# Performance work log

Measured on AMD Instinct MI355X. Metric: run time of the kernel, lower is better.

Reference implementation:

```python
import jax, jax.numpy as jnp
from jax import lax
import numpy as np

D_MODEL = 1024
BATCH = 4
SEQ = 4096
DEPTH = 2
DEC_BATCH = 32
DEC_SEQ = 64
PAST_LEN = 1024

CHUNK = 64
N_META = 16
MIX_W = D_MODEL
CONV_W = MIX_W // 4
CONV_K = 3
MLA_HEADS = 8
QK_NOPE = 64
QK_ROPE = 32
V_DIM = 64
MLA_W = MLA_HEADS * V_DIM
Q_LORA = 256
KV_LORA = 128
RWKV_HEAD = 64
RWKV_W = MIX_W - CONV_W - MLA_W
RWKV_HEADS = RWKV_W // RWKV_HEAD
DECAY_LORA = 64
ICLR_LORA = 64
SHIFT_W = 3 * RWKV_W + DECAY_LORA + ICLR_LORA
IN_SPLITS = (CONV_W, CONV_W, CONV_W, CONV_W, Q_LORA, KV_LORA, QK_ROPE, MLA_W, SHIFT_W, RWKV_W)
IN_TOTAL = sum(IN_SPLITS)
IN_OFFSETS = tuple(np.cumsum(IN_SPLITS)[:-1].tolist())
RWKV_OFFSETS = (RWKV_W, 2 * RWKV_W, 3 * RWKV_W, 3 * RWKV_W + DECAY_LORA)
ROPE_BASE = 10000.0
RMS_EPS = 1e-6
GN_EPS = 64e-5
QBLOCK = 128
NEG = -1e30
FAR_CHUNK = 2 ** 30


def rmsnorm(x, g):
    xf = x.astype(jnp.float32)
    y = xf * lax.rsqrt(jnp.mean(xf * xf, axis=-1, keepdims=True) + RMS_EPS)
    return (y * g.astype(jnp.float32)).astype(x.dtype)


def rope(x, pos):
    half = x.shape[-1] // 2
    inv = ROPE_BASE ** (-jnp.arange(half, dtype=jnp.float32) * 2.0 / x.shape[-1])
    ang = pos.astype(jnp.float32)[:, None] * inv[None, :]
    cos = jnp.cos(ang)[None, :, None, :]
    sin = jnp.sin(ang)[None, :, None, :]
    xf = x.astype(jnp.float32)
    x1, x2 = xf[..., :half], xf[..., half:]
    return jnp.concatenate([x1 * cos - x2 * sin, x1 * sin + x2 * cos], axis=-1).astype(x.dtype)


def chunk_attention(q_nope, q_rope, k_nope, k_rope, v, q_chunk, k_chunk):
    scale = (QK_NOPE + QK_ROPE) ** -0.5

    def block(args):
        qn, qr, qc = args
        s = (jnp.einsum('bqhd,bkhd->bhqk', qn, k_nope).astype(jnp.float32)
             + jnp.einsum('bqhr,bkr->bhqk', qr, k_rope).astype(jnp.float32)) * scale
        vis = k_chunk[None, :] <= qc[:, None]
        s = jnp.where(vis[None, None], s, NEG)
        p = jax.nn.softmax(s, axis=-1).astype(v.dtype)
        return jnp.einsum('bhqk,bkhd->bqhd', p, v)

    b, sq = q_nope.shape[:2]
    if sq <= QBLOCK:
        return block((q_nope, q_rope, q_chunk))
    nb = -(-sq // QBLOCK)
    pad = nb * QBLOCK - sq

    def blocks(t):
        t = jnp.pad(t, ((0, 0), (0, pad), (0, 0), (0, 0)))
        return jnp.moveaxis(t.reshape(b, nb, QBLOCK, *t.shape[2:]), 1, 0)

    qc = jnp.pad(q_chunk, (0, pad), constant_values=FAR_CHUNK).reshape(nb, QBLOCK)
    out = lax.map(block, (blocks(q_nope), blocks(q_rope), qc))
    out = jnp.moveaxis(out, 0, 1).reshape(b, nb * QBLOCK, *out.shape[3:])
    return out[:, :sq]


def rwkv7_scan(r, w, k, v, kk, a, s0):
    def step(s, inp):
        r_t, w_t, k_t, v_t, kk_t, a_t = inp
        sa = jnp.einsum('bhvk,bhk->bhv', s, -kk_t)
        s = (s * w_t[:, :, None, :] + sa[..., None] * (kk_t * a_t)[:, :, None, :]
             + v_t[..., None] * k_t[:, :, None, :])
        return s, jnp.einsum('bhvk,bhk->bhv', s, r_t)

    xs = tuple(jnp.moveaxis(t, 1, 0) for t in (r, w, k, v, kk, a))
    s, ys = lax.scan(step, s0, xs)
    return jnp.moveaxis(ys, 0, 1), s


def hybrid_layer(x, pos, q_chunk, past_chunk, ckv_past, krope_past, conv_st, shift_st, wkv_st,
                 norm_g, w_in, conv_w, q_norm_g, w_uq, kv_norm_g, w_ukv, shift_mu,
                 decay_w0, decay_w2, iclr_a0, iclr_a2, key_kk, key_ka, bonus_rk,
                 lnx_w, lnx_b, w_out):
    b, t = x.shape[:2]
    h = rmsnorm(x, norm_g)
    z = h @ w_in
    xin, bg, cg, ga, cq, ckv, kr, gb, zc, gc = jnp.split(z, IN_OFFSETS, axis=-1)

    u = cg * xin
    u_ext = jnp.concatenate([conv_st.astype(u.dtype), u], axis=1)
    conv = sum(conv_w[j] * u_ext[:, j:j + t] for j in range(CONV_K))
    y_a = bg * conv * jax.nn.silu(ga)
    new_conv = u_ext[:, -(CONV_K - 1):]

    q = (rmsnorm(cq, q_norm_g) @ w_uq).reshape(b, t, MLA_HEADS, QK_NOPE + QK_ROPE)
    q_nope = q[..., :QK_NOPE]
    q_rope = rope(q[..., QK_NOPE:], pos)
    ckv_n = rmsnorm(ckv, kv_norm_g)
    kr_r = rope(kr[:, :, None, :], pos)[:, :, 0]
    ckv_all = jnp.concatenate([ckv_past.astype(ckv_n.dtype), ckv_n], axis=1)
    kr_all = jnp.concatenate([krope_past.astype(kr_r.dtype), kr_r], axis=1)
    sk = ckv_all.shape[1]
    kv = (ckv_all @ w_ukv).reshape(b, sk, MLA_HEADS, QK_NOPE + V_DIM)
    k_chunk = jnp.concatenate([past_chunk, q_chunk])
    o = chunk_attention(q_nope, q_rope, kv[..., :QK_NOPE], kr_all, kv[..., QK_NOPE:],
                        q_chunk, k_chunk)
    y_b = o.reshape(b, t, MLA_W) * jax.nn.silu(gb)

    prev = jnp.concatenate([shift_st[:, None].astype(zc.dtype), zc[:, :-1]], axis=1)
    zs = zc + (prev - zc) * shift_mu
    r, k, v, wl, al = jnp.split(zs, RWKV_OFFSETS, axis=-1)
    w_log = -jax.nn.softplus(-(decay_w0 + jnp.tanh(wl) @ decay_w2).astype(jnp.float32)) - 0.5
    decay = jnp.exp(-jnp.exp(w_log))
    a = jax.nn.sigmoid((iclr_a0 + al @ iclr_a2).astype(jnp.float32))
    heads = lambda m: m.astype(jnp.float32).reshape(b, t, RWKV_HEADS, RWKV_HEAD)
    per_head = lambda p: p.astype(jnp.float32).reshape(RWKV_HEADS, RWKV_HEAD)
    r, k, v, decay, a = heads(r), heads(k), heads(v), heads(decay), heads(a)
    kk = k * per_head(key_kk)
    kk = kk / jnp.maximum(jnp.sqrt(jnp.sum(kk * kk, axis=-1, keepdims=True)), 1e-12)
    k = k * (1.0 + (a - 1.0) * per_head(key_ka))
    ys, s_new = rwkv7_scan(r, decay, k, v, kk, a, wkv_st.astype(jnp.float32))
    mu = jnp.mean(ys, axis=-1, keepdims=True)
    var = jnp.mean(jnp.square(ys - mu), axis=-1, keepdims=True)
    yn = (ys - mu) * lax.rsqrt(var + GN_EPS) * per_head(lnx_w) + per_head(lnx_b)
    yn = yn + jnp.sum(r * k * per_head(bonus_rk), axis=-1, keepdims=True) * v
    y_c = yn.reshape(b, t, RWKV_W).astype(x.dtype) * jax.nn.silu(gc)
    new_shift = zc[:, -1]

    y = jnp.concatenate([y_a, y_b, y_c], axis=-1) @ w_out
    return x + y, ckv_n, kr_r, new_conv, new_shift, s_new.astype(wkv_st.dtype)


def setup_inputs(seed: int = 0) -> dict:
    key = jax.random.key(seed)
    ks = jax.random.split(key, 32)
    f32 = jnp.float32
    nrm = lambda kk, shape, s: jax.random.normal(kk, shape, f32) * s
    return {
        'x_prompt': nrm(ks[0], (BATCH, SEQ, D_MODEL), 1.0),
        'x_sample': nrm(ks[1], (DEC_BATCH, DEC_SEQ, D_MODEL), 1.0),
        'cache_ckv': nrm(ks[2], (DEPTH, DEC_BATCH, PAST_LEN, KV_LORA), 1.0),
        'cache_krope': nrm(ks[3], (DEPTH, DEC_BATCH, PAST_LEN, QK_ROPE), 1.0),
        'state_conv': nrm(ks[4], (DEPTH, DEC_BATCH, CONV_K - 1, CONV_W), 1.0),
        'state_shift': nrm(ks[5], (DEPTH, DEC_BATCH, SHIFT_W), 1.0),
        'state_wkv': nrm(ks[6], (DEPTH, DEC_BATCH, RWKV_HEADS, RWKV_HEAD, RWKV_HEAD), 0.5),
        'meta_tokens': nrm(ks[7], (N_META, D_MODEL), 1.0),
        'norm_g': 1.0 + nrm(ks[8], (DEPTH, D_MODEL), 0.02),
        'w_in': nrm(ks[9], (DEPTH, D_MODEL, IN_TOTAL), D_MODEL ** -0.5),
        'conv_w': nrm(ks[10], (DEPTH, CONV_K, CONV_W), CONV_K ** -0.5),
        'q_norm_g': 1.0 + nrm(ks[11], (DEPTH, Q_LORA), 0.02),
        'w_uq': nrm(ks[12], (DEPTH, Q_LORA, MLA_HEADS * (QK_NOPE + QK_ROPE)), Q_LORA ** -0.5),
        'kv_norm_g': 1.0 + nrm(ks[13], (DEPTH, KV_LORA), 0.02),
        'w_ukv': nrm(ks[14], (DEPTH, KV_LORA, MLA_HEADS * (QK_NOPE + V_DIM)), KV_LORA ** -0.5),
        'shift_mu': jax.random.uniform(ks[15], (DEPTH, SHIFT_W), f32),
        'decay_w0': -1.0 + nrm(ks[16], (DEPTH, RWKV_W), 0.5),
        'decay_w2': nrm(ks[17], (DEPTH, DECAY_LORA, RWKV_W), 0.1 * DECAY_LORA ** -0.5),
        'iclr_a0': nrm(ks[18], (DEPTH, RWKV_W), 0.1),
        'iclr_a2': nrm(ks[19], (DEPTH, ICLR_LORA, RWKV_W), 0.1 * ICLR_LORA ** -0.5),
        'key_kk': 0.85 + nrm(ks[20], (DEPTH, RWKV_W), 0.05),
        'key_ka': 1.0 + nrm(ks[21], (DEPTH, RWKV_W), 0.05),
        'bonus_rk': nrm(ks[22], (DEPTH, RWKV_W), 0.1),
        'lnx_w': 1.0 + nrm(ks[23], (DEPTH, RWKV_W), 0.02),
        'lnx_b': nrm(ks[24], (DEPTH, RWKV_W), 0.02),
        'w_out': nrm(ks[25], (DEPTH, MIX_W, D_MODEL), (2.0 * DEPTH * MIX_W) ** -0.5),
        'final_g': 1.0 + nrm(ks[26], (D_MODEL,), 0.02),
    }


def stack_states(outs):
    return tuple(jnp.stack([o[i] for o in outs]) for i in range(5))


def reference(x_prompt, x_sample, cache_ckv, cache_krope, state_conv, state_shift, state_wkv,
              meta_tokens, norm_g, w_in, conv_w, q_norm_g, w_uq, kv_norm_g, w_ukv, shift_mu,
              decay_w0, decay_w2, iclr_a0, iclr_a2, key_kk, key_ka, bonus_rk, lnx_w, lnx_b,
              w_out, final_g):
    dt = x_prompt.dtype
    bp = x_prompt.shape[0]
    meta = jnp.broadcast_to(meta_tokens.astype(dt)[None], (bp, N_META, D_MODEL))
    hp = jnp.concatenate([meta, x_prompt], axis=1)
    tp = hp.shape[1]
    pos_p = jnp.arange(tp, dtype=jnp.int32)
    chunk_p = jnp.where(pos_p < N_META, -1, (pos_p - N_META) // CHUNK).astype(jnp.int32)
    past_chunk_p = jnp.zeros((0,), jnp.int32)
    ckv0 = jnp.zeros((bp, 0, KV_LORA), dt)
    kr0 = jnp.zeros((bp, 0, QK_ROPE), dt)
    conv0 = jnp.zeros((bp, CONV_K - 1, CONV_W), dt)
    shift0 = jnp.zeros((bp, SHIFT_W), dt)
    wkv0 = jnp.zeros((bp, RWKV_HEADS, RWKV_HEAD, RWKV_HEAD), dt)

    hs = x_sample
    ts = x_sample.shape[1]
    past = cache_ckv.shape[2]
    pos_s = past + jnp.arange(ts, dtype=jnp.int32)
    chunk_s = jnp.full((ts,), past // CHUNK, jnp.int32)
    past_chunk_s = jnp.arange(past, dtype=jnp.int32) // CHUNK

    outs_p, outs_s = [], []
    for l in range(DEPTH):
        lw = tuple(p[l] for p in (norm_g, w_in, conv_w, q_norm_g, w_uq, kv_norm_g, w_ukv,
                                   shift_mu, decay_w0, decay_w2, iclr_a0, iclr_a2, key_kk,
                                   key_ka, bonus_rk, lnx_w, lnx_b, w_out))
        hp, *st_p = hybrid_layer(hp, pos_p, chunk_p, past_chunk_p, ckv0, kr0, conv0, shift0,
                                 wkv0, *lw)
        hs, *st_s = hybrid_layer(hs, pos_s, chunk_s, past_chunk_s, cache_ckv[l], cache_krope[l],
                                 state_conv[l], state_shift[l], state_wkv[l], *lw)
        outs_p.append(st_p)
        outs_s.append(st_s)

    y_prompt = rmsnorm(hp[:, N_META:], final_g)
    y_sample = rmsnorm(hs, final_g)
    ckv_p, kr_p, conv_p, shift_p, wkv_p = stack_states(outs_p)
    ckv_s, kr_s, conv_s, shift_s, wkv_s = stack_states(outs_s)
    return (y_prompt, y_sample, ckv_p, kr_p, conv_p, shift_p, wkv_p,
            ckv_s, kr_s, conv_s, shift_s, wkv_s)
```

## Files before the change

kernel.hip:

```cpp
#include <hip/hip_runtime.h>
#include <cstdio>
#include <cstdint>
#include <type_traits>

typedef unsigned short bf16_t;
typedef short bf16x8 __attribute__((ext_vector_type(8)));
typedef float f32x4 __attribute__((ext_vector_type(4)));
typedef float f32x16 __attribute__((ext_vector_type(16)));
#define DEV __device__ __forceinline__
#define LAUNDER(x) asm volatile("" : "+v"(x))

constexpr int D = 1024;
constexpr int PT = 4112;
constexpr int NPR = 4 * PT;
constexpr int NSM = 32 * 64;
constexpr int NT = NPR + NSM;
constexpr int NTP = 18560;
constexpr int ZL = 1792;
constexpr int ZE = 1312;
constexpr int ZE_CQ = 0, ZE_CKV = 256, ZE_KR = 384, ZE_ZC = 416;
constexpr int ZL_XIN = 0, ZL_BG = 256, ZL_CG = 512, ZL_GA = 768, ZL_GB = 1024, ZL_GC = 1536;
constexpr int INP = 3200;
constexpr int KVR = 16512;
constexpr int NRW_P = 4 * 65 * 4;
// ... 392 lines not shown
  BLOAD(0)
  for (int h = 0; h < 8; ++h) {
    __syncthreads();
    {
      bf16_t* bd_ = Bs + brow * 136 + bcc;
      *(uint4*)(bd_) = bp0; *(uint4*)(bd_ + 16 * 136) = bp1; *(uint4*)(bd_ + 32 * 136) = bp2; *(uint4*)(bd_ + 48 * 136) = bp3;
      *(uint4*)(bd_ + 64 * 136) = bp4; *(uint4*)(bd_ + 80 * 136) = bp5; *(uint4*)(bd_ + 96 * 136) = bp6; *(uint4*)(bd_ + 112 * 136) = bp7;
    }
    __syncthreads();
    BLOAD(h < 7 ? h + 1 : 7)
    __builtin_amdgcn_sched_barrier(0);
    f32x16 acc[2][2];
#pragma unroll
    for (int i = 0; i < 2; ++i)
#pragma unroll
      for (int j = 0; j < 2; ++j) acc[i][j] = zero16();
    const bf16_t* as = At + (wr * 64 + l31) * 136 + hh * 8;
    const bf16_t* bs = Bs + (wc * 64 + l31) * 136 + hh * 8;
    if (wc == 0) {
#pragma unroll 2
      for (int ks = 0; ks < 8; ++ks) {
        const bf16x8 a0 = *(const bf16x8*)(as + ks * 16), a1 = *(const bf16x8*)(as + 32 * 136 + ks * 16);
        const bf16x8 b0 = *(const bf16x8*)(bs + ks * 16), b1 = *(const bf16x8*)(bs + 32 * 136 + ks * 16);
        acc[0][0] = mfma32(b0, a0, acc[0][0]); acc[0][1] = mfma32(b1, a0, acc[0][1]);
        acc[1][0] = mfma32(b0, a1, acc[1][0]); acc[1][1] = mfma32(b1, a1, acc[1][1]);
      }
#pragma unroll
      for (int i = 0; i < 2; ++i) {
        const int KRr = mt * 128 + wr * 64 + 32 * i + l31;
#pragma unroll
        for (int j = 0; j < 2; ++j)
#pragma unroll
          for (int G = 0; G < 4; ++G)
            *(uint2*)(p.Kn + ((size_t)KRr * 8 + h) * 64 + 32 * j + 8 * G + 4 * hh) = pk4(acc[i][j][4 * G], acc[i][j][4 * G + 1], acc[i][j][4 * G + 2], acc[i][j][4 * G + 3]);
      }
    } else {
#pragma unroll 2
      for (int ks = 0; ks < 8; ++ks) {
        const bf16x8 a0 = *(const bf16x8*)(as + ks * 16), a1 = *(const bf16x8*)(as + 32 * 136 + ks * 16);
        const bf16x8 b0 = *(const bf16x8*)(bs + ks * 16), b1 = *(const bf16x8*)(bs + 32 * 136 + ks * 16);
        acc[0][0] = mfma32(a0, b0, acc[0][0]); acc[0][1] = mfma32(a0, b1, acc[0][1]);
        acc[1][0] = mfma32(a1, b0, acc[1][0]); acc[1][1] = mfma32(a1, b1, acc[1][1]);
      }
#pragma unroll
      for (int j = 0; j < 2; ++j) {
        const int d = 32 * j + l31;
#pragma unroll
        for (int i = 0; i < 2; ++i)
#pragma unroll
          for (int G = 0; G < 4; ++G) {
            const int KRr = mt * 128 + wr * 64 + 32 * i + 16 * (G >> 1) + 8 * hh + 4 * (G & 1);
            *(uint2*)(p.Vt + ((size_t)h * 64 + d) * KVR + KRr) = pk4(acc[i][j][4 * G], acc[i][j][4 * G + 1], acc[i][j][4 * G + 2], acc[i][j][4 * G + 3]);
          }
      }
    }
  }
  __syncthreads();
#undef BLOAD
}
DEV void sample_prep_item(const Prm& p, int L, int it) {
  int tid = threadIdx.x; LAUNDER(tid);
  const int R = NPR + it * 128 + (tid >> 1);
  kv_prep_row(p, L, R, tid & 1, true, nullptr);
}
DEV void shift_item(const Prm& p, int L, int st) {
  int tid0 = threadIdx.x; LAUNDER(tid0);
  if (tid0 < 224) {
    const int R = st < 4 ? st * PT + (PT - 1) : NPR + (st - 4) * 64 + 63;
    const uint2 u = *(const uint2*)(p.zE + (size_t)R * ZE + ZE_ZC + 4 * tid0);
    float4 v; v.x = bflo(u.x); v.y = bfhi(u.x); v.z = bflo(u.y); v.w = bfhi(u.y);
    float* dst = st < 4 ? p.shift_p + ((size_t)L * 4 + st) * 896 : p.shift_s + ((size_t)L * 32 + (st - 4)) * 896;
    *(float4*)(dst + 4 * tid0) = v;
  }
}

DEV void lat_item(const Prm& p, int L, int j) {
  int tid = threadIdx.x; LAUNDER(tid);
  const int b = j >> 4, t = j & 15;
  const float* csrc = p.cache_ckv + (((size_t)L * 32 + b) * 1024 + 64 * t) * 128;
  const float* ksrc = p.cache_krope + (((size_t)L * 32 + b) * 1024 + 64 * t) * 32;
  {
    const int row = tid >> 2, qd = tid & 3;
    const float* s = csrc + row * 128 + 32 * qd;
    bf16_t* d = p.KL + ((size_t)b * SKEYS + 64 * t + row) * 160;
    const float4 v0 = *(const float4*)(s), v1 = *(const float4*)(s + 4), v2 = *(const float4*)(s + 8), v3 = *(const float4*)(s + 12);
    const float4 v4 = *(const float4*)(s + 16), v5 = *(const float4*)(s + 20), v6 = *(const float4*)(s + 24), v7 = *(const float4*)(s + 28);
    const float4 k0 = *(const float4*)(ksrc + row * 32 + 8 * qd), k1 = *(const float4*)(ksrc + row * 32 + 8 * qd + 4);
    uint4 a;
    a.x = pk2(v0.x, v0.y); a.y = pk2(v0.z, v0.w); a.z = pk2(v2.x, v2.y); a.w = pk2(v2.z, v2.w); *(uint4*)(d + 32 * qd) = a;
    a.x = pk2(v1.x, v1.y); a.y = pk2(v1.z, v1.w); a.z = pk2(v3.x, v3.y); a.w = pk2(v3.z, v3.w); *(uint4*)(d + 32 * qd + 8) = a;
    a.x = pk2(v4.x, v4.y); a.y = pk2(v4.z, v4.w); a.z = pk2(v6.x, v6.y); a.w = pk2(v6.z, v6.w); *(uint4*)(d + 32 * qd + 16) = a;
// ... 196 lines not shown
#pragma unroll
    for (int r = 0; r < 16; ++r) { s0[r] = __builtin_amdgcn_exp2f(s0[r]); ps += s0[r]; }
#pragma unroll
    for (int r = 0; r < 16; ++r) { s1[r] = __builtin_amdgcn_exp2f(s1[r]); ps += s1[r]; }
    l_run += ps;
    const bf16x8 pf0 = mk8(pk2(s0[0], s0[1]), pk2(s0[2], s0[3]), pk2(s0[4], s0[5]), pk2(s0[6], s0[7]));
    const bf16x8 pf1 = mk8(pk2(s0[8], s0[9]), pk2(s0[10], s0[11]), pk2(s0[12], s0[13]), pk2(s0[14], s0[15]));
    const bf16x8 pf2 = mk8(pk2(s1[0], s1[1]), pk2(s1[2], s1[3]), pk2(s1[4], s1[5]), pk2(s1[6], s1[7]));
    const bf16x8 pf3 = mk8(pk2(s1[8], s1[9]), pk2(s1[10], s1[11]), pk2(s1[12], s1[13]), pk2(s1[14], s1[15]));
    if (SAMPLE) { PV_STEP(0, pf0) PV_STEP(1, pf1) PV_STEP(2, pf2) PV_STEP(3, pf3) }
    else {
      o0 = mfma32(vf[0], pf0, o0); o1 = mfma32(vf[1], pf0, o1); o0 = mfma32(vf[2], pf1, o0); o1 = mfma32(vf[3], pf1, o1);
      o0 = mfma32(vf[4], pf2, o0); o1 = mfma32(vf[5], pf2, o1); o0 = mfma32(vf[6], pf3, o0); o1 = mfma32(vf[7], pf3, o1);
    }
#undef PV_STEP
  };

  if (SAMPLE) {
    SLOAD(0)
    for (int ti = 0; ti < ntiles; ++ti) {
      const int buf = 0;
      SWRITE(buf)
      __syncthreads();
      SWRITEK(buf)
      { const int tn = ti + 1 < ntiles ? ti + 1 : ti; SLOAD(tn) }
      sexpand(buf);
      __syncthreads();
      if (wact) { if (ti == 0) { compute_t(std::false_type{}, (const char*)Ks); freeze(); } else compute_f((const char*)Ks); }
    }
    __syncthreads();
  } else {
    const int l8 = lane >> 3, c8 = lane & 7;
    unsigned kn_o0, kn_o1, kr_o, vt_o0, vt_o1;
    { const int r = 8 * (2 * w) + l8; kn_o0 = (unsigned)((r * 8 + head) * 64 + ((c8 ^ ((r >> 1) & 7)) * 8)); }
    { const int r = 8 * (2 * w + 1) + l8; kn_o1 = (unsigned)((r * 8 + head) * 64 + ((c8 ^ ((r >> 1) & 7)) * 8)); }
    { const int r = 16 * w + (lane >> 2); kr_o = (unsigned)(r * 32 + (((lane & 3) ^ ((r >> 2) & 3)) * 8)); }
    { const int d = 8 * (2 * w) + l8; vt_o0 = (unsigned)((head * 64 + d) * KVR + ((c8 ^ ((d >> 1) & 7)) * 8)); }
    { const int d = 8 * (2 * w + 1) + l8; vt_o1 = (unsigned)((head * 64 + d) * KVR + ((c8 ^ ((d >> 1) & 7)) * 8)); }
#define GLDS16(G, Lp) __builtin_amdgcn_global_load_lds((const unsigned*)(G), (LAS3 unsigned*)(Lp), 16, 0, 0)
#define PDMA(TI, STG) { const int KR0 = sb * PT + ((TI) == 0 ? 0 : 16 + 64 * ((TI) - 1)); char* sb_ = lds + (STG) * 20480 + lane * 16; \
      const bf16_t* kn_ = p.Kn + (size_t)KR0 * 512; const bf16_t* kr_ = p.Kr + (size_t)KR0 * 32; const bf16_t* vt_ = p.Vt + KR0; \
      GLDS16(kn_ + kn_o0, sb_ + (2 * w) * 1024); GLDS16(kn_ + kn_o1, sb_ + (2 * w + 1) * 1024); GLDS16(kr_ + kr_o, sb_ + 8192 + w * 1024); \
      GLDS16(vt_ + vt_o0, sb_ + 12288 + (2 * w) * 1024); GLDS16(vt_ + vt_o1, sb_ + 12288 + (2 * w + 1) * 1024); }
    PDMA(0, 0)
    if (ntiles > 1) PDMA(1, 1)
    int stg = 0, stg2 = 2;
    for (int ti = 0; ti < ntiles; ++ti) {
      if (ti + 1 < ntiles) asm volatile("s_waitcnt vmcnt(5)" ::: "memory"); else asm volatile("s_waitcnt vmcnt(0)" ::: "memory");
      RAW_BARRIER()
      if (ti + 2 < ntiles) PDMA(ti + 2, stg2)
      const char* sp = lds + stg * 20480;
      if (ti == 0) { if (wact) compute_meta(sp); }
      else if (ti == 1) { compute_t(std::false_type{}, sp); freeze(); }
      else if (ti <= lastvis) compute_f(sp);
      stg = stg == 2 ? 0 : stg + 1; stg2 = stg2 == 2 ? 0 : stg2 + 1;
    }
    __syncthreads();
#undef PDMA
#undef GLDS16
  }
  int tk = 0x7fffffff; if (nctr && tid == 0) tk = (int)atomicAdd(nctr, 1u);
  const float lt = l_run + __shfl_xor(l_run, 32);
  if (rowvalid) {
    const float inv = 1.f / lt;
    const bf16_t* gbp = p.zL + (size_t)myrow * ZL + ZL_GB + 64 * head;
    bf16_t* op = mix + (size_t)myrow * D + 256 + 64 * head;
#pragma unroll
    for (int G = 0; G < 4; ++G) {
      const int d = 8 * G + 4 * hh;
      const uint2 g0 = *(const uint2*)(gbp + d), g1 = *(const uint2*)(gbp + 32 + d);
      *(uint2*)(op + d) = pk4(o0[4 * G] * inv * silu_(bflo(g0.x)), o0[4 * G + 1] * inv * silu_(bfhi(g0.x)), o0[4 * G + 2] * inv * silu_(bflo(g0.y)), o0[4 * G + 3] * inv * silu_(bfhi(g0.y)));
      *(uint2*)(op + 32 + d) = pk4(o1[4 * G] * inv * silu_(bflo(g1.x)), o1[4 * G + 1] * inv * silu_(bfhi(g1.x)), o1[4 * G + 2] * inv * silu_(bflo(g1.y)), o1[4 * G + 3] * inv * silu_(bfhi(g1.y)));
    }
  }
// ... 286 lines not shown
  }
#pragma unroll
  for (int t = 0; t < 2; ++t)
#pragma unroll
    for (int r = 0; r < 16; ++r) {
      const int x = (r & 3) + 8 * (r >> 2) + 4 * hh, y = l31;
      const bool keep = MODE == 0 ? (x < y) : (MODE == 1 ? (y < x) : (x <= y));
      if (!keep) D.t[t][t][r] = 0.f;
    }
}
template <int SHA> DEV void prod_fm_frag(const Frag64& A, const bf16_t* Mem, int l31, int hh, Frag64& Fo) {
#pragma unroll
  for (int tm = 0; tm < 2; ++tm)
#pragma unroll
    for (int tn = 0; tn < 2; ++tn) {
      f32x16 acc = zero16();
#pragma unroll
      for (int s = 0; s < 4; ++s) if (tile_nz<SHA>(s >> 1, tm)) acc = mfma32(A.f[s][tm], perm_frag(Mem, 32 * tn + l31, s, hh), acc);
      Fo.f[2 * tm][tn] = pack8<0>(acc); Fo.f[2 * tm + 1][tn] = pack8<1>(acc);
    }
}
template <int SHA> DEV void prod_fm(const Frag64& A, const bf16_t* Mem, int l31, int hh, Acc64& D) {
#pragma unroll
  for (int s = 0; s < 4; ++s) {
    bf16x8 mm[2];
#pragma unroll
    for (int t = 0; t < 2; ++t) mm[t] = perm_frag(Mem, 32 * t + l31, s, hh);
#pragma unroll
    for (int tm = 0; tm < 2; ++tm)
#pragma unroll
      for (int tn = 0; tn < 2; ++tn) if (tile_nz<SHA>(s >> 1, tm)) D.t[tm][tn] = mfma32(A.f[s][tm], mm[tn], D.t[tm][tn]);
  }
}
DEV void r1_item(const Prm& p, int L, int idx, char* lds) {
  int tid = threadIdx.x; LAUNDER(tid);
  const int w = __builtin_amdgcn_readfirstlane(tid >> 6);
  int lane = tid & 63, l31 = lane & 31, hh = lane >> 5;
  const int cw = w & 1, tw = w >> 1;
  bf16_t* S0 = (bf16_t*)lds;
  bf16_t* S1 = S0 + 4608; bf16_t* S2 = S1 + 4608; bf16_t* S3 = S2 + 4608; bf16_t* S4 = S3 + 4608; bf16_t* S5 = S4 + 4608; bf16_t* S6 = S5 + 4608; bf16_t* S7 = S6 + 4608;
  float* misc = (float*)(S7 + 4608);
  float* Ef = (float*)S4;
  bool prompt; int st, c, hd;
  if (idx < NRW_P) { prompt = true; st = idx / 260; const int rem = idx - st * 260; c = rem >> 2; hd = rem & 3; }
  else { prompt = false; const int j = idx - NRW_P; st = j >> 2; hd = j & 3; c = 0; }
  char* rwp = p.rw + (size_t)idx * RW_BYTES;
  const float* mu = p.shift_mu + L * 896;
  const int i1 = tid >> 2, m0 = (tid & 3) * 16;
  int R1; bool valid1, hasprev1;
  if (prompt) { const int pp = 64 * c - 48 + i1; valid1 = pp >= 0; R1 = st * PT + (valid1 ? pp : 0); hasprev1 = pp >= 1; }
  else { R1 = NPR + 64 * st + i1; valid1 = true; hasprev1 = i1 >= 1; }
  const bf16_t* zr1 = p.zE + (size_t)R1 * ZE + ZE_ZC;
  const int ti0 = 32 * tw + l31;
  int R; bool valid, hasprev;
  if (prompt) { const int pp = 64 * c - 48 + ti0; valid = pp >= 0; R = st * PT + (valid ? pp : 0); hasprev = pp >= 1; }
  else { R = NPR + 64 * st + ti0; valid = true; hasprev = ti0 >= 1; }
  const bf16_t* zr = p.zE + (size_t)R * ZE + ZE_ZC;
  const int chb = 64 * hd + 32 * cw + 4 * hh;
  uint4 la[2][2], lap[2][2]; uint2 lb[3][4], lbp[3][4];
  {
    const bf16_t* sh0 = p.zE + (size_t)(NT + (prompt ? 32 : st)) * ZE + ZE_ZC;
    const bf16_t* zp1 = hasprev1 ? zr1 - ZE : sh0;
    const bf16_t* zp = hasprev ? zr - ZE : sh0;
#pragma unroll
    for (int part = 0; part < 2; ++part)
#pragma unroll
      for (int h8 = 0; h8 < 2; ++h8) { const int col = 768 + 64 * part + m0 + 8 * h8; la[part][h8] = *(const uint4*)(zr1 + col); lap[part][h8] = *(const uint4*)(zp1 + col); }
// ... 106 lines not shown
      const float muv[4] = {m4.x, m4.y, m4.z, m4.w};
#pragma unroll
      for (int e = 0; e < 4; ++e) { float z = cur[e] + (prv[e] - cur[e]) * muv[e]; zs[part][e] = valid ? z : 0.f; }
    }
    vpk[G] = pk4(zs[2][0], zs[2][1], zs[2][2], zs[2][3]);
    const float4 a04 = *(const float4*)(misc + 384 + 64 + chl), kk4 = *(const float4*)(misc + 384 + 128 + chl), ka4 = *(const float4*)(misc + 384 + 192 + chl), bo4 = *(const float4*)(misc + 384 + 256 + chl);
    const float a0v[4] = {a04.x, a04.y, a04.z, a04.w}, kkv[4] = {kk4.x, kk4.y, kk4.z, kk4.w}, kav[4] = {ka4.x, ka4.y, ka4.z, ka4.w}, bov[4] = {bo4.x, bo4.y, bo4.z, bo4.w};
    float at[4], rt[4], bt[4], kt[4], bh[4], kh[4];
#pragma unroll
    for (int e = 0; e < 4; ++e) {
      const int r = 4 * G + e;
      const float al = sigmoid_(a0v[e] + acca[r]);
      const float kk = zs[1][e] * kkv[e] * kinv;
      const float km = zs[1][e] * (1.f + (al - 1.f) * kav[e]);
      rk += zs[0][e] * km * bov[e];
      const float gC = misc[256 + chl + e];
      const float cprev = cc_[r] - e_[r];
      const float ea = __expf(-cprev), er = __expf(-cc_[r]), ek = __builtin_amdgcn_rcpf(er), eh = ek * gC;
      const float b = kk * al;
      at[e] = -kk * ea; rt[e] = zs[0][e] * er; bt[e] = b * ek; kt[e] = km * ek; bh[e] = b * eh; kh[e] = km * eh;
    }
    *(uint2*)(S0 + ti * 72 + chl) = pk4(at[0], at[1], at[2], at[3]);
    *(uint2*)(S1 + ti * 72 + chl) = pk4(rt[0], rt[1], rt[2], rt[3]);
    *(uint2*)(S2 + ti * 72 + chl) = pk4(bt[0], bt[1], bt[2], bt[3]);
    *(uint2*)(S3 + ti * 72 + chl) = pk4(kt[0], kt[1], kt[2], kt[3]);
#pragma unroll
    for (int e = 0; e < 4; ++e) { S4[(chl + e) * 72 + ti] = f2bf(at[e]); S5[(chl + e) * 72 + ti] = f2bf(bh[e]); S6[(chl + e) * 72 + ti] = f2bf(kh[e]); S7[(chl + e) * 72 + ti] = f2bf(zs[2][e]); }
    *(uint2*)(rwp + 40960 + (ti * 64 + chl) * 2) = vpk[G];
  }
  rk += __shfl_xor(rk, 32);
  if (hh == 0) misc[(cw * 64 + ti) * 2 + 1] = rk;
  __syncthreads();
  if (valid && cw == 0 && hh == 0) p.rkb[(size_t)R * 4 + hd] = misc[ti * 2 + 1] + misc[(64 + ti) * 2 + 1];
  LAUNDER(l31); LAUNDER(hh); LAUNDER(lane);
  {
    Acc64 T;
    {
      Acc64 Mx, MTx;
      gram<SH_UP, 0>(S2, S0, l31, hh, Mx);
      gram<SH_LO, 1>(S0, S2, l31, hh, MTx);
      Frag64 fM, fMT, fT;
      to_frag<SH_UP>(Mx, fM); to_frag<SH_LO>(MTx, fMT);
      __builtin_amdgcn_sched_barrier(0);
      T = Mx;
#pragma unroll
      for (int t = 0; t < 2; ++t)
#pragma unroll
        for (int r = 0; r < 16; ++r) if ((r & 3) + 8 * (r >> 2) + 4 * hh == l31) T.t[t][t][r] += 1.f;
      T.t[1][0] = zero16();
      for (int r = 0; r < 5; ++r) {
        Frag64 fM2, fMT2;
        prod_ff_frag<SH_LO, SH_UP, SH_UP>(fMT, fM, fM2);
        prod_ff_frag<SH_UP, SH_LO, SH_LO>(fM, fMT, fMT2);
#pragma unroll
        for (int s = 0; s < 4; ++s)
#pragma unroll
          for (int t = 0; t < 2; ++t) { if (tile_nz<SH_UP>(s >> 1, t)) fM.f[s][t] = fM2.f[s][t]; if (tile_nz<SH_LO>(s >> 1, t)) fMT.f[s][t] = fMT2.f[s][t]; }
        to_frag<SH_UP>(T, fT);
        prod_ff<SH_LO, SH_UP>(fMT, fT, T);
      }
    }
    Frag64 fT;
    to_frag<SH_UP>(T, fT);
    __builtin_amdgcn_sched_barrier(0);
    if (w < 2) {
      Frag64 fW;
// ... 53 lines not shown
        Frag64 fZ; to_frag<SH_FULL>(Z, fZ);
        __builtin_amdgcn_sched_barrier(0);
        Acc64 Q; zero_acc<SH_FULL>(Q);
        prod_fm<SH_FULL>(fZ, S7, l31, hh, Q);
#pragma unroll
        for (int tx = 0; tx < 2; ++tx)
#pragma unroll
          for (int ty = 0; ty < 2; ++ty)
#pragma unroll
            for (int G = 0; G < 4; ++G)
              *(uint2*)(rwp + 16384 + clay_addr(32 * tx + 8 * G + 4 * hh, 32 * ty + l31) * 2) = pk4(Q.t[tx][ty][4 * G], Q.t[tx][ty][4 * G + 1], Q.t[tx][ty][4 * G + 2], Q.t[tx][ty][4 * G + 3]);
      } else {
        Acc64 H; gram<SH_UP, 2>(S3, S1, l31, hh, H);
        {
          Acc64 Nb; gram<SH_UP, 2>(S2, S1, l31, hh, Nb);
          Frag64 fN; to_frag<SH_UP>(Nb, fN);
          prod_ff<SH_LO, SH_UP>(fX, fN, H);
        }
        Frag64 fH; to_frag<SH_UP>(H, fH);
        __builtin_amdgcn_sched_barrier(0);
        Acc64 Y; zero_acc<SH_FULL>(Y);
        prod_fm<SH_UP>(fH, S7, l31, hh, Y);
#pragma unroll
        for (int tx = 0; tx < 2; ++tx)
#pragma unroll
          for (int ty = 0; ty < 2; ++ty)
#pragma unroll
            for (int G = 0; G < 4; ++G)
              *(uint2*)(rwp + 24576 + clay_addr(32 * tx + 8 * G + 4 * hh, 32 * ty + l31) * 2) = pk4(Y.t[tx][ty][4 * G], Y.t[tx][ty][4 * G + 1], Y.t[tx][ty][4 * G + 2], Y.t[tx][ty][4 * G + 3]);
      }
    }
  }
  __syncthreads();
}

DEV void r2_wave(const Prm& p, int L, int wi, int lane) {
  bool prompt; int st, hd, vt;
  if (wi < 64) { prompt = true; st = wi >> 4; hd = (wi >> 2) & 3; vt = wi & 3; }
  else { prompt = false; const int j = wi - 64; st = j >> 4; hd = (j >> 2) & 3; vt = j & 3; }
  const int nch = prompt ? 65 : 1;
  const int idx0 = prompt ? st * 260 + hd : NRW_P + st * 4 + hd;
  const int l16 = lane & 15, g = lane >> 4;
  f32x4 acc[4];
  float* outp;
  if (prompt) {
#pragma unroll
    for (int mt = 0; mt < 4; ++mt) acc[mt] = (f32x4){0.f, 0.f, 0.f, 0.f};
    outp = p.wkv_p + ((((size_t)L * 4 + st) * 4 + hd) * 64 + 16 * vt + l16) * 64;
  } else {
    const float* sp = p.state_wkv + ((((size_t)L * 32 + st) * 4 + hd) * 64 + 16 * vt + l16) * 64;
#pragma unroll
    for (int mt = 0; mt < 4; ++mt) acc[mt] = *(const f32x4*)(sp + 16 * mt + 4 * g);
    outp = p.wkv_s + ((((size_t)L * 32 + st) * 4 + hd) * 64 + 16 * vt + l16) * 64;
  }
  const char* rw0 = p.rw + (size_t)idx0 * RW_BYTES;
  uint4 pf[3][8]; uint2 qv[3][4];
#pragma unroll
  for (int k = 0; k < 3; ++k) {
    const int cc = k < nch ? k : nch - 1;
    const char* src = rw0 + (size_t)cc * 4 * RW_BYTES;
#pragma unroll
    for (int i = 0; i < 8; ++i) pf[k][i] = *(const uint4*)(src + (i * 64 + lane) * 16);
#pragma unroll
    for (int mt = 0; mt < 4; ++mt) qv[k][mt] = *(const uint2*)(src + 16384 + ((mt * 4 + vt) * 64 + lane) * 8);
  }
  for (int c0 = 0; c0 < nch; c0 += 3) {
#pragma unroll
    for (int k = 0; k < 3; ++k) {
      const int c = c0 + k;
      if (c < nch) {
        char* cur = (char*)rw0 + (size_t)c * 4 * RW_BYTES;
        uint4 bfr[2];
#pragma unroll
        for (int s = 0; s < 2; ++s) {
          bfr[s].x = pk2(acc[2 * s][0], acc[2 * s][1]); bfr[s].y = pk2(acc[2 * s][2], acc[2 * s][3]);
          bfr[s].z = pk2(acc[2 * s + 1][0], acc[2 * s + 1][1]); bfr[s].w = pk2(acc[2 * s + 1][2], acc[2 * s + 1][3]);
          *(uint4*)(cur + 32768 + ((vt * 2 + s) * 64 + lane) * 16) = bfr[s];
        }
#pragma unroll
        for (int mt = 0; mt < 4; ++mt) {
          f32x4 a = {bflo(qv[k][mt].x), bfhi(qv[k][mt].x), bflo(qv[k][mt].y), bfhi(qv[k][mt].y)};
#pragma unroll
          for (int s = 0; s < 2; ++s) a = mfma16(mk8(pf[k][mt * 2 + s]), mk8(bfr[s]), a);
          acc[mt] = a;
        }
        const int cn = c + 3 < nch ? c + 3 : nch - 1;
        const char* src = rw0 + (size_t)cn * 4 * RW_BYTES;
#pragma unroll
        for (int i = 0; i < 8; ++i) pf[k][i] = *(const uint4*)(src + (i * 64 + lane) * 16);
#pragma unroll
        for (int mt = 0; mt < 4; ++mt) qv[k][mt] = *(const uint2*)(src + 16384 + ((mt * 4 + vt) * 64 + lane) * 8);
      }
    }
  }
#pragma unroll
  for (int mt = 0; mt < 4; ++mt) *(f32x4*)(outp + 16 * mt + 4 * g) = acc[mt];
}

DEV void r3_wave(const Prm& p, int L, int idx, int lane, float* Y  ) {
  LAUNDER(lane);
  bool prompt; int st, c, hd;
  if (idx < NRW_P) { prompt = true; st = idx / 260; const int rem = idx - st * 260; c = rem >> 2; hd = rem & 3; }
  else { prompt = false; const int j = idx - NRW_P; st = j >> 2; hd = j & 3; c = 0; }
  const char* rwp = p.rw + (size_t)idx * RW_BYTES;
  const int l16 = lane & 15, g = lane >> 4;
  bf16_t* mix = p.zE;
  uint4 sf[4][2], gf[4][2]; uint2 qv[4][4];
#pragma unroll
  for (int vt = 0; vt < 4; ++vt)
#pragma unroll
    for (int s = 0; s < 2; ++s) sf[vt][s] = *(const uint4*)(rwp + 32768 + ((vt * 2 + s) * 64 + lane) * 16);
#pragma unroll
  for (int it = 0; it < 4; ++it) {
    gf[it][0] = *(const uint4*)(rwp + 8192 + ((it * 2 + 0) * 64 + lane) * 16); gf[it][1] = *(const uint4*)(rwp + 8192 + ((it * 2 + 1) * 64 + lane) * 16);
#pragma unroll
    for (int vt = 0; vt < 4; ++vt) qv[it][vt] = *(const uint2*)(rwp + 24576 + ((it * 4 + vt) * 64 + lane) * 8);
  }
  const float lw[4] = {p.lnx_w[L * 256 + hd * 64 + l16], p.lnx_w[L * 256 + hd * 64 + 16 + l16], p.lnx_w[L * 256 + hd * 64 + 32 + l16], p.lnx_w[L * 256 + hd * 64 + 48 + l16]};
  const float lb[4] = {p.lnx_b[L * 256 + hd * 64 + l16], p.lnx_b[L * 256 + hd * 64 + 16 + l16], p.lnx_b[L * 256 + hd * 64 + 32 + l16], p.lnx_b[L * 256 + hd * 64 + 48 + l16]};
// ... 283 lines not shown
#undef GSTAGE
#undef SETPTR
}
struct MapP1 { static DEV void map(int i, int& m0, int& n0) { int mt, nt; if (i < 18 * 192) { const int b = i / 192, r = i - b * 192; nt = r >> 3; mt = 8 * b + (r & 7); } else { nt = i - 18 * 192; mt = 144; } m0 = mt * 128; n0 = nt * 128; } };
struct MapP4 { static DEV void map(int i, int& m0, int& n0) { m0 = (i >> 3) * 128; n0 = (i & 7) * 128; } };
DEV void shift_rows_item(const Prm& p, int L, int b) {
  int tid0 = threadIdx.x; LAUNDER(tid0);
  if (tid0 < 224) {
    float4 v = make_float4(0.f, 0.f, 0.f, 0.f);
    if (b < 32) v = *(const float4*)(p.state_shift + ((size_t)L * 32 + b) * 896 + 4 * tid0);
    *(uint2*)(p.zE + (size_t)(NT + b) * ZE + ZE_ZC + 4 * tid0) = pk4(v.x, v.y, v.z, v.w);
  }
}
constexpr int N_ATT = 1312;
DEV void run_p1(const Prm& p, int L, char* lds) {
  const EpiIn epi{p, L};
  const int home = (int)(xb_xcc_id() & 7u);
  constexpr int N = 145 * 24, C = (N + 7) / 8;
  {
    XQueue q{p.ctl, 0, L, C, N, 0, home, 0};
    gemm_stream<EpiIn, MapP1>(p.xb, D, p.Wb_in + (size_t)L * INP * 1024, 1024, 1024, lds, epi, q);
  }
  unsigned* ctr = p.ctl + QCTR(3, L);
  int t = take_ticket(ctr);
  for (;;) {
    const int mt = q_publish(t, lds);
    if (mt >= 145 + 33) break;
    if (mt >= 145) { t = take_ticket(ctr); shift_rows_item(p, L, mt - 145); continue; }
    t = gemm_tile<EpiIn, 2>(p.xb, D, p.Wb_in + (size_t)L * INP * 1024, 1024, 1024, mt * 128, 24 * 128, lds, epi, ctr);
  }
}
DEV void run_p2(const Prm& p, int L, char* lds) {
  const EpiQ epq{p, L};
  constexpr int N1 = NRW, N2 = N1 + 129, N3 = N2 + 145 * 6, N4 = N3 + 16, N4b = N4 + 512, N5 = N4b + 36;
  const int N6 = L == 0 ? N5 + NWT : N5;
  unsigned* ctr = p.ctl + QCTR(0, L);
  for (;;) {
    const int id = next_item(ctr, lds);
    if (id >= N6) break;
    if (id >= N5) { conv_weights_item(p, 1, id - N5, lds); continue; }
    if (id < N1) r1_item(p, L, id, lds);
    else if (id < N2) kvproj_item(p, L, id - N1, lds);
    else if (id < N3) { const int t = id - N2, mt = t / 6, nt = t - mt * 6; gemm_tile(p.zE + ZE_CQ, ZE, p.Wb_uq + (size_t)L * 768 * 256, 256, 256, mt * 128, nt * 128, lds, epq); }
    else if (id < N4) sample_prep_item(p, L, id - N3);
    else if (id < N4b) lat_item(p, L, id - N4);
    else shift_item(p, L, id - N4b);
  }
}
DEV void run_p3(const Prm& p, int L, char* lds) {
  int tid_ = threadIdx.x; LAUNDER(tid_);
  const int lane = tid_ & 63, w = __builtin_amdgcn_readfirstlane(tid_ >> 6);
  {
    int ndone = 0;
    for (int wi = blockIdx.x * 4 + w; wi < 576; wi += gridDim.x * 4) { r2_wave(p, L, wi, lane); ++ndone; }
    if (blockIdx.x * 4 < 576) {
      asm volatile("s_waitcnt vmcnt(0)" ::: "memory");
      __syncthreads();
      if (threadIdx.x == 0) {
        int tot = 0;
        for (int wi = blockIdx.x * 4; wi < 576; wi += gridDim.x * 4) tot += (576 - wi) < 4 ? (576 - wi) : 4;
        __builtin_amdgcn_fence(__ATOMIC_RELEASE, "agent");
        asm volatile("s_waitcnt vmcnt(0)" ::: "memory");
        __hip_atomic_fetch_add(p.ctl + R2DONE(L), (unsigned)tot, __ATOMIC_RELAXED, __HIP_MEMORY_SCOPE_AGENT);
      }
    }
    (void)ndone;
  }
  unsigned* ctr = p.ctl + QCTR(1, L);
  for (;;) {
    const int q = next_item(ctr, lds);
    if (q >= 128) break;
    attn_sample(p, L, q >> 2, q & 3, lds);
  }
  {
    const int home = (int)(xb_xcc_id() & 7u);
    int k = 0;
    int tx = take_ticket(xq_ctr(p.ctl, 2, L, k, home));
    for (;;) {
      const int i = xq_resolve(p.ctl, 2, L, 128, 1024, k, home, tx, lds);
      if (i < 0) break;
      const int x = i >> 7, j = i & 127, qt = 31 - (j >> 2), pair = 4 * x + (j & 3);
      tx = attn_body<false>(p, L, pair >> 3, pair & 7, qt, lds, xq_ctr(p.ctl, 2, L, k, home));
    }
  }
  unsigned* ctr2 = p.ctl + QCTR(2, L);
  constexpr int NC = (NT + 31) / 32, NQ2 = 32 + NC + NRW / 4;
  bool r2_seen = false;
  for (;;) {
    const int q = next_item(ctr2, lds);
    if (q >= NQ2) break;
    constexpr int NR3 = NRW / 4;
    if (q >= NR3 + 32) conv_item(p, L, q - NR3 - 32);
    else if (q >= NR3) attn_item(p, L, 1280 + q - NR3, lds);
    else {
      if (!r2_seen) {
        if (threadIdx.x == 0) {
          unsigned sp = 0;
          while (__hip_atomic_load(p.ctl + R2DONE(L), __ATOMIC_RELAXED, __HIP_MEMORY_SCOPE_AGENT) < 576u) {
            __builtin_amdgcn_s_sleep(2);
            if (++sp > (1u << 22)) { atomicAdd(&p.ctl[XB_TMO], 1u); break; }
          }
          __builtin_amdgcn_fence(__ATOMIC_ACQUIRE, "agent");
          asm volatile("s_waitcnt vmcnt(0)" ::: "memory");
        }
        __syncthreads();
        r2_seen = true;
      }
      r3_wave(p, L, q * 4 + w, lane, (float*)(lds + w * 17408));
    }
  }
}
DEV void run_p4(const Prm& p, int L, char* lds) {
  const EpiOut epo{p, L};
  const int home = (int)(xb_xcc_id() & 7u);
// ... 95 lines not shown
```

Before: 1.048 ms.

## Relayout K/V caches per head, fuse query projection, merge attention queues, deepen prefetch

Kn is now stored head-major and Vt in 16-row key blocks, so the attention DMA reads contiguous per-head tiles. The six query-projection tiles per row block are replaced by one fused item that keeps A in registers, applies RMS scaling and rotary in the epilogue, and writes Q into the y_prompt buffer. r1 items take the next ticket early so the scheduler can overlap its latency. Sample attention items are merged into the per-XCC prompt attention queue, and the r2 prefetch depth goes from 3 to 4 chunks. The risks are more register pressure and changed scheduling order across items.

```diff
diff --git a/kernel.hip b/kernel.hip
--- a/kernel.hip
+++ b/kernel.hip
@@ -448,7 +448,7 @@
         for (int j = 0; j < 2; ++j)
 #pragma unroll
           for (int G = 0; G < 4; ++G)
-            *(uint2*)(p.Kn + ((size_t)KRr * 8 + h) * 64 + 32 * j + 8 * G + 4 * hh) = pk4(acc[i][j][4 * G], acc[i][j][4 * G + 1], acc[i][j][4 * G + 2], acc[i][j][4 * G + 3]);
+            *(uint2*)(p.Kn + ((size_t)h * KVR + KRr) * 64 + 32 * j + 8 * G + 4 * hh) = pk4(acc[i][j][4 * G], acc[i][j][4 * G + 1], acc[i][j][4 * G + 2], acc[i][j][4 * G + 3]);
       }
     } else {
 #pragma unroll 2
@@ -465,14 +465,109 @@
         for (int i = 0; i < 2; ++i)
 #pragma unroll
           for (int G = 0; G < 4; ++G) {
-            const int KRr = mt * 128 + wr * 64 + 32 * i + 16 * (G >> 1) + 8 * hh + 4 * (G & 1);
-            *(uint2*)(p.Vt + ((size_t)h * 64 + d) * KVR + KRr) = pk4(acc[i][j][4 * G], acc[i][j][4 * G + 1], acc[i][j][4 * G + 2], acc[i][j][4 * G + 3]);
+            const int kblk = (mt * 128 + wr * 64 + 32 * i + 16 * (G >> 1)) >> 4, kpos = 8 * hh + 4 * (G & 1);
+            *(uint2*)(p.Vt + (((size_t)h * (KVR / 16) + kblk) * 64 + d) * 16 + kpos) = pk4(acc[i][j][4 * G], acc[i][j][4 * G + 1], acc[i][j][4 * G + 2], acc[i][j][4 * G + 3]);
           }
       }
     }
   }
   __syncthreads();
 #undef BLOAD
+}
+DEV void qproj_item(const Prm& p, int L, int mt, char* lds) {
+  int tid = threadIdx.x; LAUNDER(tid);
+  const int lane = tid & 63, w = __builtin_amdgcn_readfirstlane(tid >> 6);
+  const int fr = lane & 15, fq = lane >> 4;
+  const int m0 = mt * 128;
+  const bf16_t* Bt = p.Wb_uq + (size_t)L * 768 * 256;
+  bf16_t* Qb = (bf16_t*)p.y_prompt;
+  const int sb = lane * 16, swz = sb ^ (((sb >> 9) & 1) << 5), rl = swz >> 6, cl = (swz & 63) >> 1;
+  const bf16_t* gb[4];
+#pragma unroll
+  for (int i = 0; i < 4; ++i) { const int st = 4 * w + i, r = (st >> 1) * 16 + rl, c = (st & 1) * 32 + cl; gb[i] = Bt + (size_t)r * 256 + c; }
+#define BSTAGE(S, NT_, KT_) { _Pragma("unroll") for (int i = 0; i < 4; ++i) \
+    __builtin_amdgcn_global_load_lds((const unsigned*)(gb[i] + (size_t)(NT_) * 128 * 256 + (KT_) * 64), (LAS3 unsigned*)(lds + (S) * 16384 + (4 * w + i) * 1024 + lane * 16), 16, 0, 0); }
+  BSTAGE(0, 0, 0)
+  BSTAGE(1, 0, 1)
+  float* RC = (float*)(lds + 49152); float* RS = RC + 128 * 16;
+  {
+    const int r = tid >> 1, h8 = (tid & 1) * 8, m = m0 + r, pos = pos_of(m < NT ? m : 0);
+    const float4 c0 = *(const float4*)(p.ropec + pos * 16 + h8), c1 = *(const float4*)(p.ropec + pos * 16 + h8 + 4);
+    const float4 s0 = *(const float4*)(p.ropes + pos * 16 + h8), s1 = *(const float4*)(p.ropes + pos * 16 + h8 + 4);
+    *(float4*)(RC + r * 16 + h8) = c0; *(float4*)(RC + r * 16 + h8 + 4) = c1; *(float4*)(RS + r * 16 + h8) = s0; *(float4*)(RS + r * 16 + h8 + 4) = s1;
+  }
+  bf16x8 af[8][2];
+  {
+    const bf16_t* ap = p.zE + (size_t)(m0 + 32 * w + fr) * ZE + ZE_CQ + 8 * fq;
+#pragma unroll
+    for (int kk = 0; kk < 8; ++kk)
+#pragma unroll
+      for (int mi = 0; mi < 2; ++mi) af[kk][mi] = *(const bf16x8*)(ap + (size_t)(16 * mi) * ZE + 32 * kk);
+  }
+  float rstd[2];
+#pragma unroll
+  for (int mi = 0; mi < 2; ++mi) rstd[mi] = rsqrtf(p.ssq_q[L * NTP + m0 + 32 * w + 16 * mi + fr] * (1.f / 256.f) + RMS_EPS);
+  int offB[2];
+#pragma unroll
+  for (int kh = 0; kh < 2; ++kh) offB[kh] = lds_byte(fr, kh * 32 + fq * 8);
+  int s = 0;
+  for (int nt = 0; nt < 6; ++nt) {
+    f32x4 acc[2][8];
+#pragma unroll
+    for (int i = 0; i < 2; ++i)
+#pragma unroll
+      for (int j = 0; j < 8; ++j) acc[i][j] = (f32x4){0.f, 0.f, 0.f, 0.f};
+#pragma unroll
+    for (int kt = 0; kt < 4; ++kt) {
+      if (nt == 0 && kt == 0) asm volatile("s_waitcnt vmcnt(0)" ::: "memory");
+      else if (nt == 5 && kt == 3) asm volatile("s_waitcnt vmcnt(0)" ::: "memory");
+      else if (nt > 0 && kt < 2) asm volatile("s_waitcnt vmcnt(20)" ::: "memory");
+      else asm volatile("s_waitcnt vmcnt(4)" ::: "memory");
+      RAW_BARRIER()
+      {
+        const int j2 = nt * 4 + kt + 2, s2 = s + 2 >= 3 ? s - 1 : s + 2;
+        if (j2 < 24) BSTAGE(s2, j2 >> 2, j2 & 3)
+      }
+      const char* ib = lds + s * 16384;
+#pragma unroll
+      for (int kh = 0; kh < 2; ++kh) {
+        bf16x8 bfv[8];
+#pragma unroll
+        for (int ni = 0; ni < 8; ++ni) bfv[ni] = *(const bf16x8*)(ib + offB[kh] + ni * 2048);
+        __builtin_amdgcn_sched_barrier(0);
+#pragma unroll
+        for (int mi = 0; mi < 2; ++mi)
+#pragma unroll
+          for (int ni = 0; ni < 8; ++ni) acc[mi][ni] = mfma16(bfv[ni], af[2 * kt + kh][mi], acc[mi][ni]);
+        __builtin_amdgcn_sched_barrier(0);
+      }
+      s = s + 1 >= 3 ? 0 : s + 1;
+    }
+    const int nb = nt * 128;
+#pragma unroll
+    for (int mi = 0; mi < 2; ++mi) {
+      const int rloc = 32 * w + 16 * mi + fr, m = m0 + rloc;
+#pragma unroll
+      for (int np = 0; np < 4; ++np) {
+        const int n0 = nb + 32 * np;
+        float v[2][4];
+#pragma unroll
+        for (int h2 = 0; h2 < 2; ++h2)
+#pragma unroll
+          for (int j = 0; j < 4; ++j) v[h2][j] = acc[mi][2 * np + h2][j] * rstd[mi];
+        if (((n0 >> 5) % 3) == 2) {
+          const float4 c4 = *(const float4*)(RC + rloc * 16 + 4 * fq), s4 = *(const float4*)(RS + rloc * 16 + 4 * fq);
+          const float cs[4] = {c4.x, c4.y, c4.z, c4.w}, sn[4] = {s4.x, s4.y, s4.z, s4.w};
+#pragma unroll
+          for (int j = 0; j < 4; ++j) { const float x1 = v[0][j], x2 = v[1][j]; v[0][j] = x1 * cs[j] - x2 * sn[j]; v[1][j] = x1 * sn[j] + x2 * cs[j]; }
+        }
+        *(uint2*)(Qb + (size_t)m * 768 + n0 + 4 * fq) = pk4(v[0][0], v[0][1], v[0][2], v[0][3]);
+        *(uint2*)(Qb + (size_t)m * 768 + n0 + 16 + 4 * fq) = pk4(v[1][0], v[1][1], v[1][2], v[1][3]);
+      }
+    }
+  }
+#undef BSTAGE
+  __syncthreads();
 }
 DEV void sample_prep_item(const Prm& p, int L, int it) {
   int tid = threadIdx.x; LAUNDER(tid);
@@ -735,14 +830,14 @@
   } else {
     const int l8 = lane >> 3, c8 = lane & 7;
     unsigned kn_o0, kn_o1, kr_o, vt_o0, vt_o1;
-    { const int r = 8 * (2 * w) + l8; kn_o0 = (unsigned)((r * 8 + head) * 64 + ((c8 ^ ((r >> 1) & 7)) * 8)); }
-    { const int r = 8 * (2 * w + 1) + l8; kn_o1 = (unsigned)((r * 8 + head) * 64 + ((c8 ^ ((r >> 1) & 7)) * 8)); }
+    { const int r = 8 * (2 * w) + l8; kn_o0 = (unsigned)((head * KVR + r) * 64 + ((c8 ^ ((r >> 1) & 7)) * 8)); }
+    { const int r = 8 * (2 * w + 1) + l8; kn_o1 = (unsigned)((head * KVR + r) * 64 + ((c8 ^ ((r >> 1) & 7)) * 8)); }
     { const int r = 16 * w + (lane >> 2); kr_o = (unsigned)(r * 32 + (((lane & 3) ^ ((r >> 2) & 3)) * 8)); }
-    { const int d = 8 * (2 * w) + l8; vt_o0 = (unsigned)((head * 64 + d) * KVR + ((c8 ^ ((d >> 1) & 7)) * 8)); }
-    { const int d = 8 * (2 * w + 1) + l8; vt_o1 = (unsigned)((head * 64 + d) * KVR + ((c8 ^ ((d >> 1) & 7)) * 8)); }
+    { const int d = 8 * (2 * w) + l8, c = c8 ^ ((d >> 1) & 7); vt_o0 = (unsigned)(((head * (KVR / 16) + (c >> 1)) * 64 + d) * 16 + (c & 1) * 8); }
+    { const int d = 8 * (2 * w + 1) + l8, c = c8 ^ ((d >> 1) & 7); vt_o1 = (unsigned)(((head * (KVR / 16) + (c >> 1)) * 64 + d) * 16 + (c & 1) * 8); }
 #define GLDS16(G, Lp) __builtin_amdgcn_global_load_lds((const unsigned*)(G), (LAS3 unsigned*)(Lp), 16, 0, 0)
 #define PDMA(TI, STG) { const int KR0 = sb * PT + ((TI) == 0 ? 0 : 16 + 64 * ((TI) - 1)); char* sb_ = lds + (STG) * 20480 + lane * 16; \
-      const bf16_t* kn_ = p.Kn + (size_t)KR0 * 512; const bf16_t* kr_ = p.Kr + (size_t)KR0 * 32; const bf16_t* vt_ = p.Vt + KR0; \
+      const bf16_t* kn_ = p.Kn + (size_t)KR0 * 64; const bf16_t* kr_ = p.Kr + (size_t)KR0 * 32; const bf16_t* vt_ = p.Vt + (size_t)KR0 * 64; \
       GLDS16(kn_ + kn_o0, sb_ + (2 * w) * 1024); GLDS16(kn_ + kn_o1, sb_ + (2 * w + 1) * 1024); GLDS16(kr_ + kr_o, sb_ + 8192 + w * 1024); \
       GLDS16(vt_ + vt_o0, sb_ + 12288 + (2 * w) * 1024); GLDS16(vt_ + vt_o1, sb_ + 12288 + (2 * w + 1) * 1024); }
     PDMA(0, 0)
@@ -1095,7 +1190,7 @@
       for (int tn = 0; tn < 2; ++tn) if (tile_nz<SHA>(s >> 1, tm)) D.t[tm][tn] = mfma32(A.f[s][tm], mm[tn], D.t[tm][tn]);
   }
 }
-DEV void r1_item(const Prm& p, int L, int idx, char* lds) {
+DEV int r1_item(const Prm& p, int L, int idx, char* lds, unsigned* nctr = nullptr) {
   int tid = threadIdx.x; LAUNDER(tid);
   const int w = __builtin_amdgcn_readfirstlane(tid >> 6);
   int lane = tid & 63, l31 = lane & 31, hh = lane >> 5;
@@ -1268,6 +1363,7 @@
   if (hh == 0) misc[(cw * 64 + ti) * 2 + 1] = rk;
   __syncthreads();
   if (valid && cw == 0 && hh == 0) p.rkb[(size_t)R * 4 + hd] = misc[ti * 2 + 1] + misc[(64 + ti) * 2 + 1];
+  int tk = 0x7fffffff; if (nctr && tid == 0) tk = (int)atomicAdd(nctr, 1u);
   LAUNDER(l31); LAUNDER(hh); LAUNDER(lane);
   {
     Acc64 T;
@@ -1387,6 +1483,7 @@
     }
   }
   __syncthreads();
+  return tk;
 }
 
 DEV void r2_wave(const Prm& p, int L, int wi, int lane) {
@@ -1409,9 +1506,9 @@
     outp = p.wkv_s + ((((size_t)L * 32 + st) * 4 + hd) * 64 + 16 * vt + l16) * 64;
   }
   const char* rw0 = p.rw + (size_t)idx0 * RW_BYTES;
-  uint4 pf[3][8]; uint2 qv[3][4];
-#pragma unroll
-  for (int k = 0; k < 3; ++k) {
+  uint4 pf[4][8]; uint2 qv[4][4];
+#pragma unroll
+  for (int k = 0; k < 4; ++k) {
     const int cc = k < nch ? k : nch - 1;
     const char* src = rw0 + (size_t)cc * 4 * RW_BYTES;
 #pragma unroll
@@ -1419,9 +1516,9 @@
 #pragma unroll
     for (int mt = 0; mt < 4; ++mt) qv[k][mt] = *(const uint2*)(src + 16384 + ((mt * 4 + vt) * 64 + lane) * 8);
   }
-  for (int c0 = 0; c0 < nch; c0 += 3) {
-#pragma unroll
-    for (int k = 0; k < 3; ++k) {
+  for (int c0 = 0; c0 < nch; c0 += 4) {
+#pragma unroll
+    for (int k = 0; k < 4; ++k) {
       const int c = c0 + k;
       if (c < nch) {
         char* cur = (char*)rw0 + (size_t)c * 4 * RW_BYTES;
@@ -1439,7 +1536,7 @@
           for (int s = 0; s < 2; ++s) a = mfma16(mk8(pf[k][mt * 2 + s]), mk8(bfr[s]), a);
           acc[mt] = a;
         }
-        const int cn = c + 3 < nch ? c + 3 : nch - 1;
+        const int cn = c + 4 < nch ? c + 4 : nch - 1;
         const char* src = rw0 + (size_t)cn * 4 * RW_BYTES;
 #pragma unroll
         for (int i = 0; i < 8; ++i) pf[k][i] = *(const uint4*)(src + (i * 64 + lane) * 16);
@@ -1789,19 +1886,21 @@
 }
 DEV void run_p2(const Prm& p, int L, char* lds) {
   const EpiQ epq{p, L};
-  constexpr int N1 = NRW, N2 = N1 + 129, N3 = N2 + 145 * 6, N4 = N3 + 16, N4b = N4 + 512, N5 = N4b + 36;
+  constexpr int N1 = NRW, N2 = N1 + 129, N3 = N2 + 145, N4 = N3 + 16, N4b = N4 + 512, N5 = N4b + 36;
   const int N6 = L == 0 ? N5 + NWT : N5;
   unsigned* ctr = p.ctl + QCTR(0, L);
+  int tk = take_ticket(ctr);
   for (;;) {
-    const int id = next_item(ctr, lds);
+    const int id = q_publish(tk, lds);
     if (id >= N6) break;
-    if (id >= N5) { conv_weights_item(p, 1, id - N5, lds); continue; }
-    if (id < N1) r1_item(p, L, id, lds);
-    else if (id < N2) kvproj_item(p, L, id - N1, lds);
-    else if (id < N3) { const int t = id - N2, mt = t / 6, nt = t - mt * 6; gemm_tile(p.zE + ZE_CQ, ZE, p.Wb_uq + (size_t)L * 768 * 256, 256, 256, mt * 128, nt * 128, lds, epq); }
+    if (id >= 145 + 129 && id < N3) { tk = r1_item(p, L, id - (145 + 129), lds, ctr); continue; }
+    if (id >= N5) conv_weights_item(p, 1, id - N5, lds);
+    else if (id < 145) qproj_item(p, L, id, lds);
+    else if (id < 145 + 129) kvproj_item(p, L, id - 145, lds);
     else if (id < N4) sample_prep_item(p, L, id - N3);
     else if (id < N4b) lat_item(p, L, id - N4);
     else shift_item(p, L, id - N4b);
+    tk = take_ticket(ctr);
   }
 }
 DEV void run_p3(const Prm& p, int L, char* lds) {
@@ -1823,20 +1922,22 @@
     }
     (void)ndone;
   }
-  unsigned* ctr = p.ctl + QCTR(1, L);
-  for (;;) {
-    const int q = next_item(ctr, lds);
-    if (q >= 128) break;
-    attn_sample(p, L, q >> 2, q & 3, lds);
-  }
   {
     const int home = (int)(xb_xcc_id() & 7u);
+    constexpr int XC = 144, AH = 64;
     int k = 0;
     int tx = take_ticket(xq_ctr(p.ctl, 2, L, k, home));
     for (;;) {
-      const int i = xq_resolve(p.ctl, 2, L, 128, 1024, k, home, tx, lds);
+      const int i = xq_resolve(p.ctl, 2, L, XC, 8 * XC, k, home, tx, lds);
       if (i < 0) break;
-      const int x = i >> 7, j = i & 127, qt = 31 - (j >> 2), pair = 4 * x + (j & 3);
+      const int x = i / XC, jj = i - x * XC;
+      if (jj >= AH && jj < AH + 16) {
+        const int q = x * 16 + (jj - AH);
+        attn_sample(p, L, q >> 2, q & 3, lds);
+        tx = take_ticket(xq_ctr(p.ctl, 2, L, k, home));
+        continue;
+      }
+      const int j = jj < AH ? jj : jj - 16, qt = 31 - (j >> 2), pair = 4 * x + (j & 3);
       tx = attn_body<false>(p, L, pair >> 3, pair & 7, qt, lds, xq_ctr(p.ctl, 2, L, k, home));
     }
   }
```

Measured after the change: 1.008 ms. 3.8% less time.
